# Optimization experiments

Measured on AMD Instinct MI355X. Metric: run time of the kernel, lower is better.

Reference implementation:

```python
"""Hybrid decoder trunk: 4 interleaved layers (MLA, RWKV-7, MLA, RWKV-7), each a single SiLU-gated mixer sub-layer with a 4-head memory cross-attention head group.

Inputs:  x (BATCH, SEQ, D_MODEL) float32, mem (BATCH, 256, D_MODEL) float32,
         positions (BATCH, SEQ) int32 plus per-layer parameters.
Output:  (BATCH, SEQ, D_MODEL) float32, after the final RMSNorm.
"""
import jax
import jax.numpy as jnp
from jax import lax

D_MODEL = 1024
BATCH = 4
SEQ = 8192
DEPTH = 4

N_MEM = 256
X_HEADS = 4
X_HEAD_DIM = 128
X_WIDTH = X_HEADS * X_HEAD_DIM
MLA_HEADS = 12
QK_NOPE = 128
QK_ROPE = 64
V_HEAD = 128
Q_LORA = 384
KV_LORA = 256
ROPE_THETA = 10000.0
MIX_WIDTH = MLA_HEADS * V_HEAD
INNER = MIX_WIDTH + X_WIDTH
RWKV_HEAD = 64
RWKV_HEADS = MIX_WIDTH // RWKV_HEAD
DECAY_LORA = 64
ICLR_LORA = 64
GN_EPS = 64e-5
NORM_EPS = 1e-6
Q_BLOCK = 128
N_MIXERS = 2
N_MLA = (DEPTH + 1) // 2
N_RWKV = DEPTH // 2
MLA_IN = Q_LORA + KV_LORA + QK_ROPE + X_WIDTH + INNER
RWKV_SHIFT = 3 * MIX_WIDTH + DECAY_LORA + ICLR_LORA
RWKV_IN = RWKV_SHIFT + X_WIDTH + INNER


def split_cols(u, sizes):
    out, start = [], 0
    for n in sizes:
        out.append(u[..., start:start + n])
        start += n
    return out


def rmsnorm(x, g):
    xf = x.astype(jnp.float32)
    y = xf * lax.rsqrt(jnp.mean(xf * xf, axis=-1, keepdims=True) + NORM_EPS)
    return (y * g.astype(jnp.float32)).astype(x.dtype)


def rope_tables(positions):
    inv_freq = ROPE_THETA ** (-jnp.arange(0, QK_ROPE, 2, dtype=jnp.float32) / QK_ROPE)
    ang = positions.astype(jnp.float32)[..., None] * inv_freq
    return jnp.cos(ang), jnp.sin(ang)


def apply_rope(x, cos, sin):
    cos = cos.astype(x.dtype)
    sin = sin.astype(x.dtype)
    x1, x2 = x[..., 0::2], x[..., 1::2]
    return jnp.stack([x1 * cos - x2 * sin, x1 * sin + x2 * cos], axis=-1).reshape(x.shape)


def causal_block_attention(q_nope, q_rope, k_nope, k_rope, v):
    B, S, H, _ = q_nope.shape
    n_blocks = S // Q_BLOCK
    scale = (QK_NOPE + QK_ROPE) ** -0.5
    key_idx = jnp.arange(S)

    def to_blocks(t):
        return jnp.moveaxis(t.reshape(B, n_blocks, Q_BLOCK, *t.shape[2:]), 1, 0)

    def one_block(args):
        qn, qr, blk = args
        s = (jnp.einsum('bqhd,bkhd->bhqk', qn, k_nope)
             + jnp.einsum('bqhr,bkr->bhqk', qr, k_rope)).astype(jnp.float32) * scale
        q_idx = blk * Q_BLOCK + jnp.arange(Q_BLOCK)
        s = jnp.where(key_idx[None, :] <= q_idx[:, None], s, -jnp.inf)
        p = jax.nn.softmax(s, axis=-1).astype(v.dtype)
        return jnp.einsum('bhqk,bkhd->bqhd', p, v)

    out = lax.map(one_block, (to_blocks(q_nope), to_blocks(q_rope), jnp.arange(n_blocks)))
    return jnp.moveaxis(out, 0, 1).reshape(B, S, H * V_HEAD)


def mla_mixer(c_q, c_kv, k_rope_raw, cos, sin, q_norm_g, kv_norm_g, w_uq, w_ukv):
    B, S, _ = c_q.shape
    q = (rmsnorm(c_q, q_norm_g) @ w_uq).reshape(B, S, MLA_HEADS, QK_NOPE + QK_ROPE)
    q_nope = q[..., :QK_NOPE]
    q_rope = apply_rope(q[..., QK_NOPE:], cos[:, :, None, :], sin[:, :, None, :])
    kv = (rmsnorm(c_kv, kv_norm_g) @ w_ukv).reshape(B, S, MLA_HEADS, QK_NOPE + V_HEAD)
    k_nope, v = kv[..., :QK_NOPE], kv[..., QK_NOPE:]
    k_rope = apply_rope(k_rope_raw, cos, sin)
    return causal_block_attention(q_nope, q_rope, k_nope, k_rope, v)


def rwkv7_scan(r, w, k, v, kk, a):
    B, S, H, N = r.shape

    def step(state, inp):
        r_t, w_t, k_t, v_t, kk_t, a_t = inp
        sa = jnp.einsum('bhvk,bhk->bhv', state, -kk_t)
        state = (state * w_t[:, :, None, :]
                 + sa[..., None] * (kk_t * a_t)[:, :, None, :]
                 + v_t[..., None] * k_t[:, :, None, :])
        return state, jnp.einsum('bhvk,bhk->bhv', state, r_t)

    xs = tuple(jnp.moveaxis(t, 1, 0) for t in (r, w, k, v, kk, a))
    _, y = lax.scan(step, jnp.zeros((B, H, N, N), jnp.float32), xs)
    return jnp.moveaxis(y, 0, 1)


def rwkv7_mixer(u_shift, mu, w0, w2, a0, a2, k_k, k_a, r_k, gn_w, gn_b):
    B, S, _ = u_shift.shape
    f32 = jnp.float32
    u = u_shift.astype(f32)
    u_prev = jnp.pad(u[:, :-1], ((0, 0), (1, 0), (0, 0)))
    u = u + (u_prev - u) * mu.astype(f32)
    r, k, v, wd, ad = split_cols(u, (MIX_WIDTH, MIX_WIDTH, MIX_WIDTH, DECAY_LORA, ICLR_LORA))
    w = -jax.nn.softplus(-(w0.astype(f32) + jnp.tanh(wd) @ w2.astype(f32))) - 0.5
    decay = jnp.exp(-jnp.exp(w))
    a = jax.nn.sigmoid(a0.astype(f32) + ad @ a2.astype(f32))

    def heads(t):
        return t.reshape(B, S, RWKV_HEADS, RWKV_HEAD)

    kk = heads(k * k_k.astype(f32))
    kk = kk / jnp.maximum(jnp.linalg.norm(kk, axis=-1, keepdims=True), 1e-12)
    k = k * (1.0 + (a - 1.0) * k_a.astype(f32))
    r, decay, k, v, a = heads(r), heads(decay), heads(k), heads(v), heads(a)
    y = rwkv7_scan(r, decay, k, v, kk, a)
    mean = jnp.mean(y, axis=-1, keepdims=True)
    var = jnp.mean(jnp.square(y - mean), axis=-1, keepdims=True)
    y = (y - mean) * lax.rsqrt(var + GN_EPS)
    y = y * gn_w.astype(f32).reshape(RWKV_HEADS, RWKV_HEAD) + gn_b.astype(f32).reshape(RWKV_HEADS, RWKV_HEAD)
    bonus = jnp.sum(r * k * r_k.astype(f32).reshape(RWKV_HEADS, RWKV_HEAD), axis=-1, keepdims=True) * v
    return (y + bonus).reshape(B, S, MIX_WIDTH).astype(u_shift.dtype)


def memory_attention(q, mem_k, mem_v):
    B, S = q.shape[:2]
    s = jnp.einsum('bshd,bmhd->bhsm', q, mem_k).astype(jnp.float32) * X_HEAD_DIM ** -0.5
    p = jax.nn.softmax(s, axis=-1).astype(mem_v.dtype)
    return jnp.einsum('bhsm,bmhd->bshd', p, mem_v).reshape(B, S, X_WIDTH)


def setup_inputs(seed: int = 0) -> dict:
    key = jax.random.key(seed)
    ks = iter(jax.random.split(key, 32))

    def nrm(shape, scale):
        return scale * jax.random.normal(next(ks), shape, jnp.float32)

    def gain(shape):
        return 1.0 + nrm(shape, 0.02)

    def unif(shape, lo, hi):
        return jax.random.uniform(next(ks), shape, jnp.float32, lo, hi)

    x = nrm((BATCH, SEQ, D_MODEL), 1.0)
    mem = nrm((BATCH, N_MEM, D_MODEL), 1.0)
    offset = jax.random.randint(next(ks), (BATCH, 1), 0, 4096, dtype=jnp.int32)
    positions = (offset + jnp.arange(SEQ, dtype=jnp.int32)[None, :]).astype(jnp.int32)
    return {
        'x': x,
        'mem': mem,
        'positions': positions,
        'norm_g': gain((DEPTH, D_MODEL)),
        'mem_norm_g': gain((DEPTH, D_MODEL)),
        'w_mem_kv': nrm((DEPTH, D_MODEL, 2 * X_WIDTH), D_MODEL ** -0.5),
        'w_in_mla': nrm((N_MLA, D_MODEL, MLA_IN), D_MODEL ** -0.5),
        'mla_q_norm_g': gain((N_MLA, Q_LORA)),
        'mla_kv_norm_g': gain((N_MLA, KV_LORA)),
        'mla_w_uq': nrm((N_MLA, Q_LORA, MLA_HEADS * (QK_NOPE + QK_ROPE)), Q_LORA ** -0.5),
        'mla_w_ukv': nrm((N_MLA, KV_LORA, MLA_HEADS * (QK_NOPE + V_HEAD)), KV_LORA ** -0.5),
        'w_in_rwkv': nrm((N_RWKV, D_MODEL, RWKV_IN), D_MODEL ** -0.5),
        'rwkv_mu': unif((N_RWKV, RWKV_SHIFT), 0.0, 1.0),
        'rwkv_w0': unif((N_RWKV, MIX_WIDTH), -6.0, -1.0),
        'rwkv_w2': nrm((N_RWKV, DECAY_LORA, MIX_WIDTH), 0.1 * DECAY_LORA ** -0.5),
        'rwkv_a0': nrm((N_RWKV, MIX_WIDTH), 0.1),
        'rwkv_a2': nrm((N_RWKV, ICLR_LORA, MIX_WIDTH), 0.1 * ICLR_LORA ** -0.5),
        'rwkv_k_k': 0.85 + nrm((N_RWKV, MIX_WIDTH), 0.02),
        'rwkv_k_a': gain((N_RWKV, MIX_WIDTH)),
        'rwkv_r_k': nrm((N_RWKV, MIX_WIDTH), 0.1),
        'rwkv_gn_w': gain((N_RWKV, MIX_WIDTH)),
        'rwkv_gn_b': nrm((N_RWKV, MIX_WIDTH), 0.02),
        'w_out': nrm((DEPTH, INNER, D_MODEL), INNER ** -0.5),
        'final_g': gain((D_MODEL,)),
    }


def reference(x, mem, positions, norm_g, mem_norm_g, w_mem_kv, w_in_mla, mla_q_norm_g,
              mla_kv_norm_g, mla_w_uq, mla_w_ukv, w_in_rwkv, rwkv_mu, rwkv_w0, rwkv_w2,
              rwkv_a0, rwkv_a2, rwkv_k_k, rwkv_k_a, rwkv_r_k, rwkv_gn_w, rwkv_gn_b,
              w_out, final_g):
    B, S, _ = x.shape
    M = mem.shape[1]
    cos, sin = rope_tables(positions)
    for i in range(DEPTH):
        h = rmsnorm(x, norm_g[i])
        m = rmsnorm(mem, mem_norm_g[i])
        mem_k, mem_v = split_cols(m @ w_mem_kv[i], (X_WIDTH, X_WIDTH))
        mem_k = mem_k.reshape(B, M, X_HEADS, X_HEAD_DIM)
        mem_v = mem_v.reshape(B, M, X_HEADS, X_HEAD_DIM)
        j = i // N_MIXERS
        if i % N_MIXERS == 0:
            u = h @ w_in_mla[j]
            c_q, c_kv, k_rope_raw, q_mem, gate = split_cols(
                u, (Q_LORA, KV_LORA, QK_ROPE, X_WIDTH, INNER))
            mix = mla_mixer(c_q, c_kv, k_rope_raw, cos, sin, mla_q_norm_g[j],
                            mla_kv_norm_g[j], mla_w_uq[j], mla_w_ukv[j])
        else:
            u = h @ w_in_rwkv[j]
            u_shift, q_mem, gate = split_cols(u, (RWKV_SHIFT, X_WIDTH, INNER))
            mix = rwkv7_mixer(u_shift, rwkv_mu[j], rwkv_w0[j], rwkv_w2[j], rwkv_a0[j],
                              rwkv_a2[j], rwkv_k_k[j], rwkv_k_a[j], rwkv_r_k[j],
                              rwkv_gn_w[j], rwkv_gn_b[j])
        mem_out = memory_attention(q_mem.reshape(B, S, X_HEADS, X_HEAD_DIM), mem_k, mem_v)
        y = jnp.concatenate([mix, mem_out], axis=-1) * jax.nn.silu(gate)
        x = x + y @ w_out[i]
    return rmsnorm(x, final_g)
```

## Files before the change

kernel.hip:

```cpp
#include <hip/hip_runtime.h>
#include <hip/hip_cooperative_groups.h>
#include <cstdio>
#include <cstring>
namespace cg = cooperative_groups;

#define PROBE_MASK 0
#define EXTRA_SYNCS 0
#define HYP1 0
#define HYP2 0
#define HYP3 0
#define HYP4 0
#define HYP5 0
#define HYP6 0
#ifndef MULTI_LAUNCH
#define MULTI_LAUNCH 0
#endif

#define DI __device__ __forceinline__
typedef unsigned short u16;
typedef __attribute__((ext_vector_type(8))) short bf16x8;
typedef __attribute__((ext_vector_type(16))) float f32x16;
typedef __attribute__((ext_vector_type(2))) __bf16 bf2_t;
typedef __attribute__((ext_vector_type(2))) float f2_t;
typedef __attribute__((ext_vector_type(4))) unsigned u32x4;
typedef __attribute__((ext_vector_type(2))) unsigned u32x2;
#define MFMA32(a, b, c) __builtin_amdgcn_mfma_f32_32x32x16_bf16((a), (b), (c), 0, 0, 0)

constexpr int SEQ = 8192, TC = 16384;
constexpr int LDU_M = 3264, LDU_R = 7296;
constexpr int M_CQ = 0, M_CKV = 384, M_KR = 640, M_QM = 704, M_GATE = 1216;
constexpr int R_R = 0, R_K = 1536, R_V = 3072, R_WD = 4608, R_AD = 4672, R_QM = 4736, R_GATE = 5248;
constexpr int SHIFTW = 4736;

constexpr size_t OFF_WT_MEMKV = 0;
constexpr size_t OFF_WT_INMLA = OFF_WT_MEMKV + 4ull * 1024 * 1024 * 2;
constexpr size_t OFF_WT_UQ    = OFF_WT_INMLA + 2ull * 3328 * 1024 * 2;
constexpr size_t OFF_WT_UKV   = OFF_WT_UQ + 2ull * 2304 * 384 * 2;
constexpr size_t OFF_WT_INRW  = OFF_WT_UKV + 2ull * 3072 * 256 * 2;
constexpr size_t OFF_WT_OUT   = OFF_WT_INRW + 2ull * 7296 * 1024 * 2;
constexpr size_t OFF_MEMH     = OFF_WT_OUT + 4ull * 1024 * 2048 * 2;
constexpr size_t OFF_MEMK     = OFF_MEMH + 4ull * 1024 * 1024 * 2;
constexpr size_t OFF_MEMVT    = OFF_MEMK + 4ull * 4 * 4 * 256 * 128 * 2;
constexpr size_t OFF_COS      = OFF_MEMVT + 4ull * 4 * 4 * 256 * 128 * 2;
constexpr size_t OFF_SIN      = OFF_COS + 32768ull * 32 * 4;
constexpr size_t OFF_CNT      = OFF_SIN + 32768ull * 32 * 4;
constexpr size_t OFF_BAR      = OFF_CNT + 4096;
constexpr size_t OFF_STATE    = OFF_BAR + 256;
constexpr size_t OFF_BND      = OFF_STATE + 96ull * 4096 * 4;
constexpr size_t OFF_H        = OFF_BND + 5ull * 4736 * 2 + 128;
constexpr size_t OFF_R        = OFF_H + 16384ull * 1024 * 2;
constexpr size_t OFF_U        = OFF_R;
constexpr size_t OFF_Q        = OFF_R + 16384ull * 3264 * 2;
constexpr size_t OFF_K        = OFF_Q + 2ull * 12 * 8192 * 192 * 2;
constexpr size_t OFF_VT       = OFF_K + 2ull * 12 * 8192 * 192 * 2;
constexpr size_t OFF_YR       = OFF_R + 16384ull * 7296 * 2;
constexpr size_t OFF_BV       = OFF_YR + 16384ull * 1536 * 2;
constexpr size_t OFF_ST       = OFF_BV + 16384ull * 1536 * 2;
constexpr size_t OFF_BS       = OFF_ST + 16384ull * 24 * 4 * 4;
constexpr size_t WS_NEED      = OFF_BS + 16384ull * 24 * 4;

constexpr int SMEM_BYTES = 110592;

struct Params {
  const float *x, *mem; const int* pos;
  const float *norm_g, *mem_norm_g, *w_mem_kv, *w_in_mla, *q_norm_g, *kv_norm_g, *w_uq, *w_ukv, *w_in_rwkv;
  const float *mu, *w0, *w2, *a0, *a2, *k_k, *k_a, *r_k, *gn_w, *gn_b, *w_out, *final_g;
  float* out; char* ws;
};

DI int otid() { int t = threadIdx.x; asm volatile("" : "+v"(t)); return t; }
DI float bf2f(unsigned v) { return __uint_as_float(v << 16); }
DI unsigned pack2(float a, float b) { f2_t v = {a, b}; bf2_t r = __builtin_convertvector(v, bf2_t); return __builtin_bit_cast(unsigned, r); }
DI u16 f2bf(float a) { return (u16)(pack2(a, 0.f) & 0xffffu); }
DI float ex2(float x) { return __builtin_amdgcn_exp2f(x); }
DI float fexp(float x) { return __builtin_amdgcn_exp2f(x * 1.4426950408889634f); }
DI float frcp(float x) { return __builtin_amdgcn_rcpf(x); }
DI float silu(float g) { return g * frcp(1.f + fexp(-g)); }
DI float wave_sum(float v) { for (int o = 32; o > 0; o >>= 1) v += __shfl_xor(v, o); return v; }
DI int crow(int reg, int h) { return (reg & 3) + 8 * (reg >> 2) + 4 * h; }
DI float dppf(float x, const int ctrl_sel) {
  int xi;
  if (ctrl_sel == 0) xi = __builtin_amdgcn_update_dpp(0, __float_as_int(x), 0xB1, 0xf, 0xf, true);
  else if (ctrl_sel == 1) xi = __builtin_amdgcn_update_dpp(0, __float_as_int(x), 0x4E, 0xf, 0xf, true);
  else xi = __builtin_amdgcn_update_dpp(0, __float_as_int(x), 0x141, 0xf, 0xf, true);
  return __int_as_float(xi);
}
DI float red4(float x) { x += dppf(x, 0); x += dppf(x, 1); return x; }
DI float red8(float x) { x += dppf(x, 0); x += dppf(x, 1); x += dppf(x, 2); return x; }
DI int gtok(bool rw, int c, int lr) { return rw ? ((lr >> 12) * 8192 + c * 4096 + (lr & 4095)) : (c * 16384 + lr); }
DI void unpack8(const uint4& v, float* f) {
  f[0] = bf2f(v.x & 0xffffu); f[1] = bf2f(v.x >> 16); f[2] = bf2f(v.y & 0xffffu); f[3] = bf2f(v.y >> 16);
  f[4] = bf2f(v.z & 0xffffu); f[5] = bf2f(v.z >> 16); f[6] = bf2f(v.w & 0xffffu); f[7] = bf2f(v.w >> 16);
}
DI uint4 pack8(const float* f) { uint4 v; v.x = pack2(f[0], f[1]); v.y = pack2(f[2], f[3]); v.z = pack2(f[4], f[5]); v.w = pack2(f[6], f[7]); return v; }

DI void transpose_tile(const float* __restrict__ src, u16* __restrict__ dst, int K, int N, int tk, int tn, int drow, float* tile) {
  const int tid = otid();
  __syncthreads();
#pragma unroll
  for (int i = 0; i < 4; ++i) {
    int kr = (tid >> 4) + 16 * i, nc = (tid & 15) * 4;
    float4 v = *(const float4*)(src + (size_t)(tk * 64 + kr) * N + tn * 64 + nc);
    tile[kr * 65 + nc] = v.x; tile[kr * 65 + nc + 1] = v.y; tile[kr * 65 + nc + 2] = v.z; tile[kr * 65 + nc + 3] = v.w;
  }
  __syncthreads();
#pragma unroll
  for (int i = 0; i < 2; ++i) {
    int n = (tid >> 3) + 32 * i, kc = (tid & 7) * 8;
    float f[8];
#pragma unroll
    for (int e = 0; e < 8; ++e) f[e] = tile[(kc + e) * 65 + n];
    *(uint4*)(dst + (size_t)(drow + n) * K + tk * 64 + kc) = pack8(f);
  }
}

DI void rms_row_bf16(const float* __restrict__ src, const float* __restrict__ g, u16* __restrict__ dst, int lane) {
  float4 v[4]; float ss = 0.f;
#pragma unroll
  for (int i = 0; i < 4; ++i) { v[i] = *(const float4*)(src + i * 256 + lane * 4); ss += v[i].x * v[i].x + v[i].y * v[i].y + v[i].z * v[i].z + v[i].w * v[i].w; }
  ss = wave_sum(ss);
  float rs = rsqrtf(ss * (1.f / 1024.f) + 1e-6f);
#pragma unroll
  for (int i = 0; i < 4; ++i) {
    float4 gg = *(const float4*)(g + i * 256 + lane * 4);
    uint2 o; o.x = pack2(v[i].x * rs * gg.x, v[i].y * rs * gg.y); o.y = pack2(v[i].z * rs * gg.z, v[i].w * rs * gg.w);
    *(uint2*)(dst + i * 256 + lane * 4) = o;
  }
}

DI void phase_prep(const Params& p, char* smem) {
  const int tid = otid(), G = gridDim.x, bid = blockIdx.x;
  char* ws = p.ws;
  if (bid == 0) for (int i = tid; i < 1024; i += 256) ((int*)(ws + OFF_CNT))[i] = 0;
  float* tile = (float*)smem;
  for (int g0 = bid; g0 < 9168; g0 += G) {
    int g = g0;
    const float* src = nullptr; u16* dst = nullptr; int K = 0, N = 0; size_t dstr = 0; bool ukv = false;
    if (g < 1024) { src = p.w_mem_kv; dst = (u16*)(ws + OFF_WT_MEMKV); K = 1024; N = 1024; dstr = 1024ull * 1024; }
    else if ((g -= 1024) < 1632) { src = p.w_in_mla; dst = (u16*)(ws + OFF_WT_INMLA); K = 1024; N = 3264; dstr = 3328ull * 1024; }
    else if ((g -= 1632) < 432) { src = p.w_uq; dst = (u16*)(ws + OFF_WT_UQ); K = 384; N = 2304; dstr = 2304ull * 384; }
    else if ((g -= 432) < 384) { src = p.w_ukv; dst = (u16*)(ws + OFF_WT_UKV); K = 256; N = 3072; dstr = 3072ull * 256; ukv = true; }
    else if ((g -= 384) < 3648) { src = p.w_in_rwkv; dst = (u16*)(ws + OFF_WT_INRW); K = 1024; N = 7296; dstr = 7296ull * 1024; }
    else { g -= 3648; src = p.w_out; dst = (u16*)(ws + OFF_WT_OUT); K = 2048; N = 1024; dstr = 1024ull * 2048; }
    int ntn = N >> 6, per = (K >> 6) * ntn;
// ... 606 lines not shown
      for (int kk = 0; kk < 4; ++kk) {
        if (kk < 3) {
#pragma unroll
          for (int dt = 0; dt < 4; ++dt) va[(kk + 1) & 1][dt] = *(const bf16x8*)(v0 + (32 * dt) * 72 + 16 * (kk + 1));
        }
        __builtin_amdgcn_sched_barrier(0);
#pragma unroll
        for (int dt = 0; dt < 4; ++dt) o[dt] = MFMA32(va[kk & 1][dt], pf[kk], o[dt]);
        __builtin_amdgcn_sched_barrier(0);
      }
    }
    __syncthreads();
  };
  for (int kt4 = 0; kt4 < nktp; kt4 += 4) {
    body(kt4 + 0, kstB, vstB, sa0, sa1, sb0, sb1); body(kt4 + 1, kstA, vstA, sb0, sb1, sa0, sa1);
    body(kt4 + 2, kstB, vstB, sa0, sa1, sb0, sb1); body(kt4 + 3, kstA, vstA, sb0, sb1, sa0, sa1);
  }
  const float lt = l + __shfl_xor(l, 32);
  const float inv = 1.f / lt;
  if (dry) return;
  u16* yrow = Yp + (size_t)(32 * w + r) * ldy;
#pragma unroll
  for (int dt = 0; dt < 4; ++dt)
#pragma unroll
    for (int g = 0; g < 4; ++g) {
      const int d = 32 * dt + 8 * g + 4 * h;
      uint2 gv = *(const uint2*)(yrow + d);
      float g0 = bf2f(gv.x & 0xffffu), g1 = bf2f(gv.x >> 16), g2 = bf2f(gv.y & 0xffffu), g3 = bf2f(gv.y >> 16);
      uint2 ov;
      ov.x = pack2(o[dt][4 * g] * inv * silu(g0), o[dt][4 * g + 1] * inv * silu(g1));
      ov.y = pack2(o[dt][4 * g + 2] * inv * silu(g2), o[dt][4 * g + 3] * inv * silu(g3));
      *(uint2*)(yrow + d) = ov;
    }
}

DI void memattn_item(const Params& p, int L, int c, int item, char* smem, bool dry) {
  const bool rw = L & 1;
  const int ldu = rw ? LDU_R : LDU_M, oq = rw ? R_QM : M_QM, og = rw ? R_GATE : M_GATE;
  const int tile = item >> 2, xh = item & 3;
  const int b = gtok(rw, c, tile * 128) >> 13;
  u16* U = (u16*)(p.ws + OFF_U);
  const u16* MK = (const u16*)(p.ws + OFF_MEMK) + (size_t)((L * 4 + b) * 4 + xh) * 256 * 128;
  const u16* MV = (const u16*)(p.ws + OFF_MEMVT) + (size_t)((L * 4 + b) * 4 + xh) * 128 * 256;
  attn_item<128>(U + (size_t)tile * 128 * ldu + oq + xh * 128, ldu, MK, MV, 256, 4, 0, false,
                 0.08838834764831845f * 1.4426950408889634f, U + (size_t)tile * 128 * ldu + og + 1536 + xh * 128, ldu, smem, dry);
}

DI void phase_attn(const Params& p, int L, int c, char* smem, int* s_item, bool dry) {
  int* cnt = (int*)(p.ws + OFF_CNT) + 64 + ((L * 2 + c) * 2 + (dry ? 1 : 0)) * 16;
  u16* U = (u16*)(p.ws + OFF_U);
  const u16* Q = (const u16*)(p.ws + OFF_Q); const u16* Kb = (const u16*)(p.ws + OFF_K); const u16* Vt = (const u16*)(p.ws + OFF_VT);
  const int xcc = (int)(__builtin_amdgcn_s_getreg((3 << 11) | 20) & 7u);
  for (int k = 0; k < 8; ++k) {
    const int x = (xcc + k) & 7;
    for (;;) {
      __syncthreads();
      if (otid() == 0) *s_item = atomicAdd(cnt + x, 1);
      __syncthreads();
      const int item = *s_item;
      if (item >= 192) break;
      const int qt = 63 - (item & 63), bh = 3 * x + (item >> 6);
      const int lb = bh / 12, head = bh - lb * 12;
      const int q0 = qt * 128;
      attn_item_c<192>(Q + ((size_t)(lb * 12 + head) * 8192 + q0) * 192, 192, Kb + (size_t)(lb * 12 + head) * 8192 * 192,
                     Vt + (size_t)(lb * 12 + head) * 128 * 8192, 8192, 2 * (qt + 1), q0,
                     0.07216878364870323f * 1.4426950408889634f,
                     U + (size_t)(lb * 8192 + q0) * LDU_M + M_GATE + head * 128, LDU_M, smem, dry);
    }
  }
  for (;;) {
    __syncthreads();
    if (otid() == 0) *s_item = atomicAdd(cnt + 8, 1);
    __syncthreads();
    const int item = *s_item;
    if (item >= 512) break;
    memattn_item(p, L, c, item, smem, dry);
  }
}

DI void scan_item(const Params& p, int L, int c, int item, char* smem, bool dry) {
  const int tid = otid(), w = tid >> 6, lane = tid & 63, r = lane & 31, h = lane >> 5;
  const int j = L >> 1;
  const int b = item / 48, rem = item - b * 48, head = rem >> 1, half = rem & 1;
  float* PA  = (float*)smem;
  float* Vst = PA + 32 * 5 * 64;
  float* Yst = Vst + 32 * 32;
  float* PRM = Yst + 32 * 32;
  float* BON = PRM + 10 * 64;
  u16* A1  = (u16*)(BON + 32);
  u16* W2t = A1 + 2 * 32 * 72;
  float* LO  = (float*)(W2t + 2 * 64 * 72);
  const u16* U = (const u16*)(p.ws + OFF_U);
  const u16* BND = (const u16*)(p.ws + OFF_BND);
  u16* YR = (u16*)(p.ws + OFF_YR); u16* BV = (u16*)(p.ws + OFF_BV);
  float* ST = (float*)(p.ws + OFF_ST); float* BS = (float*)(p.ws + OFF_BS);
  float* STATE = (float*)(p.ws + OFF_STATE);
  __syncthreads();
  if (tid < 64) {
    const float* mu = p.mu + j * SHIFTW;
    const int hc = head * 64 + tid;
    PRM[0 * 64 + tid] = mu[R_R + hc]; PRM[1 * 64 + tid] = mu[R_K + hc]; PRM[2 * 64 + tid] = mu[R_WD + tid]; PRM[3 * 64 + tid] = mu[R_AD + tid];
    PRM[4 * 64 + tid] = p.w0[j * 1536 + hc]; PRM[5 * 64 + tid] = p.a0[j * 1536 + hc]; PRM[6 * 64 + tid] = p.k_k[j * 1536 + hc];
    PRM[7 * 64 + tid] = p.k_a[j * 1536 + hc]; PRM[8 * 64 + tid] = p.r_k[j * 1536 + hc];
    PRM[9 * 64 + tid] = (tid < 32) ? mu[R_V + head * 64 + 32 * half + tid] : 0.f;
  }
  for (int e = tid; e < 8192; e += 256) {
    int arr = e >> 12, jj = (e >> 6) & 63, cc = e & 63;
    const float* src = (arr ? p.a2 : p.w2) + (size_t)j * 64 * 1536;
    W2t[(arr * 64 + cc) * 72 + jj] = f2bf(src[jj * 1536 + head * 64 + cc]);
  }
  const int rowl = lane >> 3, ks = lane & 7, row32 = 8 * w + rowl;
  float S[8];
  {
    float* sp = STATE + ((size_t)((b * 24 + head) * 64 + 32 * half + row32)) * 64 + 8 * ks;
#pragma unroll
    for (int i = 0; i < 8; ++i) S[i] = (c == 0) ? 0.f : sp[i];
  }
  const int tt = tid >> 3, cs = tid & 7;
  uint4 Rr_c, Rr_p, Rk_c, Rk_p, Rw_c, Rw_p, Ra_c, Ra_p, Rv_c, Rv_p;
  const uint4 zero4 = {0u, 0u, 0u, 0u};
  auto load_raw = [&](int tc) {
    const int lr = b * 4096 + tc * 32 + tt;
    const int s = c * 4096 + tc * 32 + tt;
    const u16* cur = U + (size_t)lr * LDU_R;
    const u16* prv = (s == 0) ? (BND + (size_t)4 * SHIFTW) : ((s == 4096 && c == 1) ? (BND + (size_t)b * SHIFTW) : (cur - LDU_R));
    Rr_c = *(const uint4*)(cur + R_R + head * 64 + cs * 8);  Rr_p = *(const uint4*)(prv + R_R + head * 64 + cs * 8);
    Rk_c = *(const uint4*)(cur + R_K + head * 64 + cs * 8);  Rk_p = *(const uint4*)(prv + R_K + head * 64 + cs * 8);
    Rw_c = *(const uint4*)(cur + R_WD + cs * 8);             Rw_p = *(const uint4*)(prv + R_WD + cs * 8);
    Ra_c = *(const uint4*)(cur + R_AD + cs * 8);             Ra_p = *(const uint4*)(prv + R_AD + cs * 8);
    const int vo = R_V + head * 64 + 32 * half + (cs & 3) * 8;
    Rv_c = *(const uint4*)(cur + vo);                        Rv_p = *(const uint4*)(prv + vo);
  };
  uint4 d_y = zero4, d_v = zero4; float d_sm = 0.f, d_sq = 0.f; int d_lr = -1;
  auto flush_out = [&]() {
    if (cs < 4 && !dry && d_lr >= 0) {
      const size_t o = (size_t)d_lr * 1536 + head * 64 + 32 * half + cs * 8;
      *(uint4*)(YR + o) = d_y;
      *(uint4*)(BV + o) = d_v;
      if (cs == 0) {
        float* stp = ST + ((size_t)(d_lr * 24 + head) * 2 + half) * 2;
        stp[0] = d_sm; stp[1] = d_sq;
      }
    }
  };
  load_raw(0);
  __syncthreads();
  for (int tc = 0; tc < 128; ++tc) {
    const int lr = b * 4096 + tc * 32 + tt;
    float rm[8], km[8];
    {
      float cu[8], pv[8], t8[8];
      unpack8(Rr_c, cu); unpack8(Rr_p, pv);
#pragma unroll
      for (int e = 0; e < 8; ++e) rm[e] = cu[e] + (pv[e] - cu[e]) * PRM[0 * 64 + cs * 8 + e];
      unpack8(Rk_c, cu); unpack8(Rk_p, pv);
#pragma unroll
      for (int e = 0; e < 8; ++e) km[e] = cu[e] + (pv[e] - cu[e]) * PRM[1 * 64 + cs * 8 + e];
      unpack8(Rw_c, cu); unpack8(Rw_p, pv);
#pragma unroll
      for (int e = 0; e < 8; ++e) {
        float xw = cu[e] + (pv[e] - cu[e]) * PRM[2 * 64 + cs * 8 + e];
        float ee = ex2(xw * 2.8853900817779268f);
        t8[e] = 1.f - 2.f * frcp(ee + 1.f);
      }
      *(uint4*)(A1 + (0 * 32 + tt) * 72 + cs * 8) = pack8(t8);
      unpack8(Ra_c, cu); unpack8(Ra_p, pv);
#pragma unroll
      for (int e = 0; e < 8; ++e) t8[e] = cu[e] + (pv[e] - cu[e]) * PRM[3 * 64 + cs * 8 + e];
      *(uint4*)(A1 + (1 * 32 + tt) * 72 + cs * 8) = pack8(t8);
      unpack8(Rv_c, cu); unpack8(Rv_p, pv);
      if (cs < 4) {
#pragma unroll
        for (int e = 0; e < 8; ++e) Vst[tt * 32 + cs * 8 + e] = cu[e] + (pv[e] - cu[e]) * PRM[9 * 64 + cs * 8 + e];
      }
    }
    __syncthreads();
    {
      const int arr = w >> 1, nt = w & 1;
      f32x16 acc;
#pragma unroll
      for (int e = 0; e < 16; ++e) acc[e] = 0.f;
#pragma unroll
      for (int k4 = 0; k4 < 4; ++k4) {
        bf16x8 a = *(const bf16x8*)(A1 + (arr * 32 + r) * 72 + 16 * k4 + 8 * h);
        bf16x8 bw = *(const bf16x8*)(W2t + (arr * 64 + 32 * nt + r) * 72 + 16 * k4 + 8 * h);
        acc = MFMA32(a, bw, acc);
      }
#pragma unroll
      for (int e = 0; e < 16; ++e) LO[(arr * 32 + crow(e, h)) * 64 + 32 * nt + r] = acc[e];
    }
    __syncthreads();
    float lw[8], la[8];
    {
      float4 t0 = *(const float4*)(LO + (0 * 32 + tt) * 64 + cs * 8), t1 = *(const float4*)(LO + (0 * 32 + tt) * 64 + cs * 8 + 4);
      lw[0] = t0.x; lw[1] = t0.y; lw[2] = t0.z; lw[3] = t0.w; lw[4] = t1.x; lw[5] = t1.y; lw[6] = t1.z; lw[7] = t1.w;
      t0 = *(const float4*)(LO + (1 * 32 + tt) * 64 + cs * 8); t1 = *(const float4*)(LO + (1 * 32 + tt) * 64 + cs * 8 + 4);
      la[0] = t0.x; la[1] = t0.y; la[2] = t0.z; la[3] = t0.w; la[4] = t1.x; la[5] = t1.y; la[6] = t1.z; la[7] = t1.w;
    }
    {
      float dec[8], kk[8], av[8], kp[8];
      float ssq = 0.f, bon = 0.f;
#pragma unroll
      for (int e = 0; e < 8; ++e) {
        const int ch = cs * 8 + e;
        const float sg = frcp(1.f + fexp(-(lw[e] + PRM[4 * 64 + ch])));
        dec[e] = ex2(-0.8750340f * sg);
        float a = frcp(1.f + fexp(-(la[e] + PRM[5 * 64 + ch])));
        av[e] = a;
        kk[e] = km[e] * PRM[6 * 64 + ch];
        ssq += kk[e] * kk[e];
        kp[e] = km[e] * (1.f + (a - 1.f) * PRM[7 * 64 + ch]);
        bon += rm[e] * kp[e] * PRM[8 * 64 + ch];
      }
      ssq = red8(ssq); bon = red8(bon);
      const float inv = 1.f / fmaxf(sqrtf(ssq), 1e-12f);
      float nk[8], bb[8];
#pragma unroll
      for (int e = 0; e < 8; ++e) { float kn = kk[e] * inv; nk[e] = -kn; bb[e] = kn * av[e]; }
      float* pa = PA + tt * 320 + cs * 8;
      *(float4*)(pa) = make_float4(dec[0], dec[1], dec[2], dec[3]); *(float4*)(pa + 4) = make_float4(dec[4], dec[5], dec[6], dec[7]);
      *(float4*)(pa + 64) = make_float4(nk[0], nk[1], nk[2], nk[3]); *(float4*)(pa + 68) = make_float4(nk[4], nk[5], nk[6], nk[7]);
      *(float4*)(pa + 128) = make_float4(bb[0], bb[1], bb[2], bb[3]); *(float4*)(pa + 132) = make_float4(bb[4], bb[5], bb[6], bb[7]);
      *(float4*)(pa + 192) = make_float4(kp[0], kp[1], kp[2], kp[3]); *(float4*)(pa + 196) = make_float4(kp[4], kp[5], kp[6], kp[7]);
      *(float4*)(pa + 256) = make_float4(rm[0], rm[1], rm[2], rm[3]); *(float4*)(pa + 260) = make_float4(rm[4], rm[5], rm[6], rm[7]);
      if (cs == 0) BON[tt] = bon;
    }
    __syncthreads();
    if (tc + 1 < 128) load_raw(tc + 1);
    flush_out();
    {
      const float* pa0 = PA + ks * 8;
      const float* vs0 = Vst + row32;
      float4 d0 = *(const float4*)(pa0), d1 = *(const float4*)(pa0 + 4);
      float4 n0 = *(const float4*)(pa0 + 64), n1 = *(const float4*)(pa0 + 68);
      float4 b0 = *(const float4*)(pa0 + 128), b1 = *(const float4*)(pa0 + 132);
      float4 k0 = *(const float4*)(pa0 + 192), k1 = *(const float4*)(pa0 + 196);
      float4 r0 = *(const float4*)(pa0 + 256), r1 = *(const float4*)(pa0 + 260);
      float vv = vs0[0];
#pragma unroll 4
      for (int t = 0; t < 32; ++t) {
        const float* pa = pa0 + (t + 1) * 320;
        const float4 xd0 = *(const float4*)(pa), xd1 = *(const float4*)(pa + 4);
        const float4 xn0 = *(const float4*)(pa + 64), xn1 = *(const float4*)(pa + 68);
        const float4 xb0 = *(const float4*)(pa + 128), xb1 = *(const float4*)(pa + 132);
        const float4 xk0 = *(const float4*)(pa + 192), xk1 = *(const float4*)(pa + 196);
        const float4 xr0 = *(const float4*)(pa + 256), xr1 = *(const float4*)(pa + 260);
        const float xvv = vs0[(t + 1) * 32];
        __builtin_amdgcn_sched_barrier(0);
        float sa0 = S[0] * n0.x, sa1 = S[1] * n0.y;
        sa0 = fmaf(S[2], n0.z, sa0); sa1 = fmaf(S[3], n0.w, sa1);
        sa0 = fmaf(S[4], n1.x, sa0); sa1 = fmaf(S[5], n1.y, sa1);
        sa0 = fmaf(S[6], n1.z, sa0); sa1 = fmaf(S[7], n1.w, sa1);
        float sa = red8(sa0 + sa1);
        S[0] = fmaf(sa, b0.x, fmaf(S[0], d0.x, vv * k0.x)); S[1] = fmaf(sa, b0.y, fmaf(S[1], d0.y, vv * k0.y));
        S[2] = fmaf(sa, b0.z, fmaf(S[2], d0.z, vv * k0.z)); S[3] = fmaf(sa, b0.w, fmaf(S[3], d0.w, vv * k0.w));
        S[4] = fmaf(sa, b1.x, fmaf(S[4], d1.x, vv * k1.x)); S[5] = fmaf(sa, b1.y, fmaf(S[5], d1.y, vv * k1.y));
        S[6] = fmaf(sa, b1.z, fmaf(S[6], d1.z, vv * k1.z)); S[7] = fmaf(sa, b1.w, fmaf(S[7], d1.w, vv * k1.w));
        float y0 = S[0] * r0.x, y1 = S[1] * r0.y;
        y0 = fmaf(S[2], r0.z, y0); y1 = fmaf(S[3], r0.w, y1);
        y0 = fmaf(S[4], r1.x, y0); y1 = fmaf(S[5], r1.y, y1);
        y0 = fmaf(S[6], r1.z, y0); y1 = fmaf(S[7], r1.w, y1);
        float y = red8(y0 + y1);
        if (ks == 0) Yst[t * 32 + row32] = y;

        d0 = xd0; d1 = xd1; n0 = xn0; n1 = xn1; b0 = xb0; b1 = xb1; k0 = xk0; k1 = xk1; r0 = xr0; r1 = xr1; vv = xvv;
      }
    }
    __syncthreads();
    {
      const int c4 = cs & 3;
      float y8[8], v8[8];
      float4 t0 = *(const float4*)(Yst + tt * 32 + c4 * 8), t1 = *(const float4*)(Yst + tt * 32 + c4 * 8 + 4);
      y8[0] = t0.x; y8[1] = t0.y; y8[2] = t0.z; y8[3] = t0.w; y8[4] = t1.x; y8[5] = t1.y; y8[6] = t1.z; y8[7] = t1.w;
      float sm = 0.f, sq = 0.f;
#pragma unroll
      for (int e = 0; e < 8; ++e) { sm += y8[e]; sq += y8[e] * y8[e]; }
      sm = red4(sm); sq = red4(sq);
      const float bon = BON[tt];
      t0 = *(const float4*)(Vst + tt * 32 + c4 * 8); t1 = *(const float4*)(Vst + tt * 32 + c4 * 8 + 4);
      v8[0] = t0.x * bon; v8[1] = t0.y * bon; v8[2] = t0.z * bon; v8[3] = t0.w * bon; v8[4] = t1.x * bon; v8[5] = t1.y * bon; v8[6] = t1.z * bon; v8[7] = t1.w * bon;
      d_y = pack8(y8); d_v = pack8(v8); d_sm = sm; d_sq = sq; d_lr = lr;
    }
  }
  flush_out();
  if (c == 0 && !dry) {
    float* sp = STATE + ((size_t)((b * 24 + head) * 64 + 32 * half + row32)) * 64 + 8 * ks;
#pragma unroll
    for (int i = 0; i < 8; ++i) sp[i] = S[i];
  }
}

DI void phase_scan(const Params& p, int L, int c, char* smem, int* s_item, bool dry) {
  for (int item = blockIdx.x; item < 192; item += gridDim.x) scan_item(p, L, c, item, smem, dry);
  int* cnt = (int*)(p.ws + OFF_CNT) + 64 + ((L * 2 + c) * 2 + (dry ? 1 : 0)) * 16 + 8;
  for (;;) {
    __syncthreads();
    if (otid() == 0) *s_item = atomicAdd(cnt, 1);
    __syncthreads();
    const int item = *s_item;
    if (item >= 512) break;
    memattn_item(p, L, c, item, smem, dry);
  }
}

DI void phase_finalize(const Params& p, int L, int c, bool dry) {
  const int j = L >> 1;
  u16* U = (u16*)(p.ws + OFF_U);
  const u16* YR = (const u16*)(p.ws + OFF_YR); const u16* BV = (const u16*)(p.ws + OFF_BV);
  const float* ST = (const float*)(p.ws + OFF_ST);
  const int G = gridDim.x;
  for (int idx = blockIdx.x * 256 + otid(); idx < TC * 192; idx += G * 256) {
    const int lr = idx / 192, c8 = idx - lr * 192, ch0 = c8 * 8, head = ch0 >> 6;
    const float4 st = *(const float4*)(ST + (size_t)(lr * 24 + head) * 4);
    const float mean = (st.x + st.z) * (1.f / 64.f);
    const float var = (st.y + st.w) * (1.f / 64.f) - mean * mean;
    const float rstd = rsqrtf(fmaxf(var, 0.f) + 64e-5f);
    float y[8], bv[8], g[8], o[8];
    unpack8(*(const uint4*)(YR + (size_t)lr * 1536 + ch0), y);
    unpack8(*(const uint4*)(BV + (size_t)lr * 1536 + ch0), bv);
    u16* gp = U + (size_t)lr * LDU_R + R_GATE + ch0;
    unpack8(*(const uint4*)gp, g);
    const float* gw = p.gn_w + j * 1536 + ch0; const float* gb = p.gn_b + j * 1536 + ch0;
#pragma unroll
    for (int e = 0; e < 8; ++e) o[e] = ((y[e] - mean) * rstd * gw[e] + gb[e] + bv[e]) * silu(g[e]);
    if (!dry) *(uint4*)gp = pack8(o);
  }
  if (c == 0) {
    u16* BND = (u16*)(p.ws + OFF_BND);
    for (int idx = blockIdx.x * 256 + otid(); idx < 4 * (SHIFTW / 8); idx += G * 256) {
      const int b = idx / (SHIFTW / 8), cc = idx - b * (SHIFTW / 8);
      *(uint4*)(BND + (size_t)b * SHIFTW + cc * 8) = *(const uint4*)(U + (size_t)(b * 4096 + 4095) * LDU_R + cc * 8);
    }
  }
}

enum { PH_PREP = 0, PH_NORM, PH_GEMM_IN, PH_KVPREP, PH_GEMM_UP, PH_ATTN, PH_SCAN, PH_FINALIZE, PH_GEMM_OUT, PH_FINAL };
constexpr int NSTEPS = 42;

DI void decode_step(int step, int& ph, int& L, int& c) {
  if (step == 0) { ph = PH_PREP; L = 0; c = 0; return; }
  if (step == NSTEPS - 1) { ph = PH_FINAL; L = 0; c = 0; return; }
  int s = step - 1;
  int pr = s / 20, rem = s - pr * 20;
  if (rem < 11) {
    L = 2 * pr;
    int k;
    if (rem < 6) { c = 0; k = rem; } else { c = 1; k = rem - 5; }
    ph = (k == 0) ? PH_NORM : (k == 1) ? PH_GEMM_IN : (k == 2) ? PH_KVPREP : (k == 3) ? PH_GEMM_UP : (k == 4) ? PH_ATTN : PH_GEMM_OUT;
  } else {
    rem -= 11; L = 2 * pr + 1;
    int k;
    if (rem < 5) { c = 0; k = rem; } else { c = 1; k = rem - 4; }
    ph = (k == 0) ? PH_NORM : (k == 1) ? PH_GEMM_IN : (k == 2) ? PH_SCAN : (k == 3) ? PH_FINALIZE : PH_GEMM_OUT;
  }
}

DI void run_step(const Params& p, int ph, int L, int c, char* smem, int* s_item, bool dry_in, int vt) {
  const bool dry = dry_in && !(HYP5 && (ph == PH_GEMM_IN || ph == PH_GEMM_UP));
  char* ws = p.ws;
  const bool rw = L & 1;
  const int j = L >> 1;
  switch (ph) {
    case PH_PREP: phase_prep(p, smem); break;
    case PH_NORM:
      phase_norm(p, L, c);
// ... 127 lines not shown
```

Measured before the change: 12.39 ms.

## Software-pipeline RWKV scan: overlap next chunk prep with current recurrence

The RWKV-7 scan loop used to run each 32-token chunk as a strict sequence: load, prepare, LoRA MFMA, decay/key math, then the serial recurrence. Now the preparation of chunk tc+1 (and the global loads for tc+2) is split into stages interleaved with four 8-step slices of the serial recurrence of chunk tc. The goal is to hide the preprocessing and global-load latency behind the latency-bound state update. This needs double-buffered PA/Yst and triple-buffered Vst/BON in shared memory, so SMEM_BYTES grows from 110592 to 149504. On the last chunks the code also runs extra speculative loads and prep work past the end.

```diff
diff --git a/kernel.hip b/kernel.hip
--- a/kernel.hip
+++ b/kernel.hip
@@ -59,7 +59,7 @@
 constexpr size_t OFF_BS       = OFF_ST + 16384ull * 24 * 4 * 4;
 constexpr size_t WS_NEED      = OFF_BS + 16384ull * 24 * 4;
 
-constexpr int SMEM_BYTES = 110592;
+constexpr int SMEM_BYTES = 149504;
 
 struct Params {
   const float *x, *mem; const int* pos;
@@ -832,18 +832,18 @@
   const int tid = otid(), w = tid >> 6, lane = tid & 63, r = lane & 31, h = lane >> 5;
   const int j = L >> 1;
   const int b = item / 48, rem = item - b * 48, head = rem >> 1, half = rem & 1;
-  float* PA  = (float*)smem;
-  float* Vst = PA + 32 * 5 * 64;
-  float* Yst = Vst + 32 * 32;
-  float* PRM = Yst + 32 * 32;
-  float* BON = PRM + 10 * 64;
-  u16* A1  = (u16*)(BON + 32);
+  float* PAb  = (float*)smem;
+  float* Vstb = PAb + 2 * 10240;
+  float* Ystb = Vstb + 3 * 1024;
+  float* PRM  = Ystb + 2 * 1024;
+  float* BONb = PRM + 10 * 64;
+  u16* A1  = (u16*)(BONb + 96);
   u16* W2t = A1 + 2 * 32 * 72;
   float* LO  = (float*)(W2t + 2 * 64 * 72);
   const u16* U = (const u16*)(p.ws + OFF_U);
   const u16* BND = (const u16*)(p.ws + OFF_BND);
   u16* YR = (u16*)(p.ws + OFF_YR); u16* BV = (u16*)(p.ws + OFF_BV);
-  float* ST = (float*)(p.ws + OFF_ST); float* BS = (float*)(p.ws + OFF_BS);
+  float* ST = (float*)(p.ws + OFF_ST);
   float* STATE = (float*)(p.ws + OFF_STATE);
   __syncthreads();
   if (tid < 64) {
@@ -866,7 +866,7 @@
 #pragma unroll
     for (int i = 0; i < 8; ++i) S[i] = (c == 0) ? 0.f : sp[i];
   }
-  const int tt = tid >> 3, cs = tid & 7;
+  const int tt = tid >> 3, cs = tid & 7, c4 = cs & 3;
   uint4 Rr_c, Rr_p, Rk_c, Rk_p, Rw_c, Rw_p, Ra_c, Ra_p, Rv_c, Rv_p;
   const uint4 zero4 = {0u, 0u, 0u, 0u};
   auto load_raw = [&](int tc) {
@@ -878,7 +878,7 @@
     Rk_c = *(const uint4*)(cur + R_K + head * 64 + cs * 8);  Rk_p = *(const uint4*)(prv + R_K + head * 64 + cs * 8);
     Rw_c = *(const uint4*)(cur + R_WD + cs * 8);             Rw_p = *(const uint4*)(prv + R_WD + cs * 8);
     Ra_c = *(const uint4*)(cur + R_AD + cs * 8);             Ra_p = *(const uint4*)(prv + R_AD + cs * 8);
-    const int vo = R_V + head * 64 + 32 * half + (cs & 3) * 8;
+    const int vo = R_V + head * 64 + 32 * half + c4 * 8;
     Rv_c = *(const uint4*)(cur + vo);                        Rv_p = *(const uint4*)(prv + vo);
   };
   uint4 d_y = zero4, d_v = zero4; float d_sm = 0.f, d_sq = 0.f; int d_lr = -1;
@@ -893,53 +893,49 @@
       }
     }
   };
-  load_raw(0);
-  __syncthreads();
-  for (int tc = 0; tc < 128; ++tc) {
-    const int lr = b * 4096 + tc * 32 + tt;
-    float rm[8], km[8];
-    {
-      float cu[8], pv[8], t8[8];
-      unpack8(Rr_c, cu); unpack8(Rr_p, pv);
-#pragma unroll
-      for (int e = 0; e < 8; ++e) rm[e] = cu[e] + (pv[e] - cu[e]) * PRM[0 * 64 + cs * 8 + e];
-      unpack8(Rk_c, cu); unpack8(Rk_p, pv);
-#pragma unroll
-      for (int e = 0; e < 8; ++e) km[e] = cu[e] + (pv[e] - cu[e]) * PRM[1 * 64 + cs * 8 + e];
-      unpack8(Rw_c, cu); unpack8(Rw_p, pv);
-#pragma unroll
-      for (int e = 0; e < 8; ++e) {
-        float xw = cu[e] + (pv[e] - cu[e]) * PRM[2 * 64 + cs * 8 + e];
-        float ee = ex2(xw * 2.8853900817779268f);
-        t8[e] = 1.f - 2.f * frcp(ee + 1.f);
-      }
-      *(uint4*)(A1 + (0 * 32 + tt) * 72 + cs * 8) = pack8(t8);
-      unpack8(Ra_c, cu); unpack8(Ra_p, pv);
-#pragma unroll
-      for (int e = 0; e < 8; ++e) t8[e] = cu[e] + (pv[e] - cu[e]) * PRM[3 * 64 + cs * 8 + e];
-      *(uint4*)(A1 + (1 * 32 + tt) * 72 + cs * 8) = pack8(t8);
-      unpack8(Rv_c, cu); unpack8(Rv_p, pv);
-      if (cs < 4) {
-#pragma unroll
-        for (int e = 0; e < 8; ++e) Vst[tt * 32 + cs * 8 + e] = cu[e] + (pv[e] - cu[e]) * PRM[9 * 64 + cs * 8 + e];
-      }
-    }
-    __syncthreads();
-    {
-      const int arr = w >> 1, nt = w & 1;
-      f32x16 acc;
-#pragma unroll
-      for (int e = 0; e < 16; ++e) acc[e] = 0.f;
-#pragma unroll
-      for (int k4 = 0; k4 < 4; ++k4) {
-        bf16x8 a = *(const bf16x8*)(A1 + (arr * 32 + r) * 72 + 16 * k4 + 8 * h);
-        bf16x8 bw = *(const bf16x8*)(W2t + (arr * 64 + 32 * nt + r) * 72 + 16 * k4 + 8 * h);
-        acc = MFMA32(a, bw, acc);
-      }
-#pragma unroll
-      for (int e = 0; e < 16; ++e) LO[(arr * 32 + crow(e, h)) * 64 + 32 * nt + r] = acc[e];
-    }
-    __syncthreads();
+  float rm[8], km[8];
+  auto prep1 = [&](float* Vst) {
+    float cu[8], pv[8], t8[8];
+    unpack8(Rr_c, cu); unpack8(Rr_p, pv);
+#pragma unroll
+    for (int e = 0; e < 8; ++e) rm[e] = cu[e] + (pv[e] - cu[e]) * PRM[0 * 64 + cs * 8 + e];
+    unpack8(Rk_c, cu); unpack8(Rk_p, pv);
+#pragma unroll
+    for (int e = 0; e < 8; ++e) km[e] = cu[e] + (pv[e] - cu[e]) * PRM[1 * 64 + cs * 8 + e];
+    unpack8(Rw_c, cu); unpack8(Rw_p, pv);
+#pragma unroll
+    for (int e = 0; e < 8; ++e) {
+      float xw = cu[e] + (pv[e] - cu[e]) * PRM[2 * 64 + cs * 8 + e];
+      float ee = ex2(xw * 2.8853900817779268f);
+      t8[e] = 1.f - 2.f * frcp(ee + 1.f);
+    }
+    *(uint4*)(A1 + (0 * 32 + tt) * 72 + cs * 8) = pack8(t8);
+    unpack8(Ra_c, cu); unpack8(Ra_p, pv);
+#pragma unroll
+    for (int e = 0; e < 8; ++e) t8[e] = cu[e] + (pv[e] - cu[e]) * PRM[3 * 64 + cs * 8 + e];
+    *(uint4*)(A1 + (1 * 32 + tt) * 72 + cs * 8) = pack8(t8);
+    unpack8(Rv_c, cu); unpack8(Rv_p, pv);
+    float v8[8];
+#pragma unroll
+    for (int e = 0; e < 8; ++e) v8[e] = cu[e] + (pv[e] - cu[e]) * PRM[9 * 64 + c4 * 8 + e];
+    *(float4*)(Vst + tt * 32 + c4 * 8) = make_float4(v8[0], v8[1], v8[2], v8[3]);
+    *(float4*)(Vst + tt * 32 + c4 * 8 + 4) = make_float4(v8[4], v8[5], v8[6], v8[7]);
+  };
+  auto prep3 = [&]() {
+    const int arr = w >> 1, nt = w & 1;
+    f32x16 acc;
+#pragma unroll
+    for (int e = 0; e < 16; ++e) acc[e] = 0.f;
+#pragma unroll
+    for (int k4 = 0; k4 < 4; ++k4) {
+      bf16x8 a = *(const bf16x8*)(A1 + (arr * 32 + r) * 72 + 16 * k4 + 8 * h);
+      bf16x8 bw = *(const bf16x8*)(W2t + (arr * 64 + 32 * nt + r) * 72 + 16 * k4 + 8 * h);
+      acc = MFMA32(a, bw, acc);
+    }
+#pragma unroll
+    for (int e = 0; e < 16; ++e) LO[(arr * 32 + crow(e, h)) * 64 + 32 * nt + r] = acc[e];
+  };
+  auto prep4 = [&](float* PA, float* BON) {
     float lw[8], la[8];
     {
       float4 t0 = *(const float4*)(LO + (0 * 32 + tt) * 64 + cs * 8), t1 = *(const float4*)(LO + (0 * 32 + tt) * 64 + cs * 8 + 4);
@@ -947,90 +943,115 @@
       t0 = *(const float4*)(LO + (1 * 32 + tt) * 64 + cs * 8); t1 = *(const float4*)(LO + (1 * 32 + tt) * 64 + cs * 8 + 4);
       la[0] = t0.x; la[1] = t0.y; la[2] = t0.z; la[3] = t0.w; la[4] = t1.x; la[5] = t1.y; la[6] = t1.z; la[7] = t1.w;
     }
-    {
-      float dec[8], kk[8], av[8], kp[8];
-      float ssq = 0.f, bon = 0.f;
-#pragma unroll
-      for (int e = 0; e < 8; ++e) {
-        const int ch = cs * 8 + e;
-        const float sg = frcp(1.f + fexp(-(lw[e] + PRM[4 * 64 + ch])));
-        dec[e] = ex2(-0.8750340f * sg);
-        float a = frcp(1.f + fexp(-(la[e] + PRM[5 * 64 + ch])));
-        av[e] = a;
-        kk[e] = km[e] * PRM[6 * 64 + ch];
-        ssq += kk[e] * kk[e];
-        kp[e] = km[e] * (1.f + (a - 1.f) * PRM[7 * 64 + ch]);
-        bon += rm[e] * kp[e] * PRM[8 * 64 + ch];
-      }
-      ssq = red8(ssq); bon = red8(bon);
-      const float inv = 1.f / fmaxf(sqrtf(ssq), 1e-12f);
-      float nk[8], bb[8];
-#pragma unroll
-      for (int e = 0; e < 8; ++e) { float kn = kk[e] * inv; nk[e] = -kn; bb[e] = kn * av[e]; }
-      float* pa = PA + tt * 320 + cs * 8;
-      *(float4*)(pa) = make_float4(dec[0], dec[1], dec[2], dec[3]); *(float4*)(pa + 4) = make_float4(dec[4], dec[5], dec[6], dec[7]);
-      *(float4*)(pa + 64) = make_float4(nk[0], nk[1], nk[2], nk[3]); *(float4*)(pa + 68) = make_float4(nk[4], nk[5], nk[6], nk[7]);
-      *(float4*)(pa + 128) = make_float4(bb[0], bb[1], bb[2], bb[3]); *(float4*)(pa + 132) = make_float4(bb[4], bb[5], bb[6], bb[7]);
-      *(float4*)(pa + 192) = make_float4(kp[0], kp[1], kp[2], kp[3]); *(float4*)(pa + 196) = make_float4(kp[4], kp[5], kp[6], kp[7]);
-      *(float4*)(pa + 256) = make_float4(rm[0], rm[1], rm[2], rm[3]); *(float4*)(pa + 260) = make_float4(rm[4], rm[5], rm[6], rm[7]);
-      if (cs == 0) BON[tt] = bon;
-    }
+    float dec[8], kk[8], av[8], kp[8];
+    float ssq = 0.f, bon = 0.f;
+#pragma unroll
+    for (int e = 0; e < 8; ++e) {
+      const int ch = cs * 8 + e;
+      const float sg = frcp(1.f + fexp(-(lw[e] + PRM[4 * 64 + ch])));
+      dec[e] = ex2(-0.8750340f * sg);
+      float a = frcp(1.f + fexp(-(la[e] + PRM[5 * 64 + ch])));
+      av[e] = a;
+      kk[e] = km[e] * PRM[6 * 64 + ch];
+      ssq += kk[e] * kk[e];
+      kp[e] = km[e] * (1.f + (a - 1.f) * PRM[7 * 64 + ch]);
+      bon += rm[e] * kp[e] * PRM[8 * 64 + ch];
+    }
+    ssq = red8(ssq); bon = red8(bon);
+    const float inv = 1.f / fmaxf(sqrtf(ssq), 1e-12f);
+    float nk[8], bb[8];
+#pragma unroll
+    for (int e = 0; e < 8; ++e) { float kn = kk[e] * inv; nk[e] = -kn; bb[e] = kn * av[e]; }
+    float* pa = PA + tt * 320 + cs * 8;
+    *(float4*)(pa) = make_float4(dec[0], dec[1], dec[2], dec[3]); *(float4*)(pa + 4) = make_float4(dec[4], dec[5], dec[6], dec[7]);
+    *(float4*)(pa + 64) = make_float4(nk[0], nk[1], nk[2], nk[3]); *(float4*)(pa + 68) = make_float4(nk[4], nk[5], nk[6], nk[7]);
+    *(float4*)(pa + 128) = make_float4(bb[0], bb[1], bb[2], bb[3]); *(float4*)(pa + 132) = make_float4(bb[4], bb[5], bb[6], bb[7]);
+    *(float4*)(pa + 192) = make_float4(kp[0], kp[1], kp[2], kp[3]); *(float4*)(pa + 196) = make_float4(kp[4], kp[5], kp[6], kp[7]);
+    *(float4*)(pa + 256) = make_float4(rm[0], rm[1], rm[2], rm[3]); *(float4*)(pa + 260) = make_float4(rm[4], rm[5], rm[6], rm[7]);
+    BON[tt] = bon;
+  };
+  float4 d0, d1, n0, n1, b0, b1, k0, k1, r0, r1; float vv;
+  auto step_load = [&](const float* PA, const float* Vst, int t) {
+    const float* pa = PA + t * 320 + ks * 8;
+    d0 = *(const float4*)(pa); d1 = *(const float4*)(pa + 4);
+    n0 = *(const float4*)(pa + 64); n1 = *(const float4*)(pa + 68);
+    b0 = *(const float4*)(pa + 128); b1 = *(const float4*)(pa + 132);
+    k0 = *(const float4*)(pa + 192); k1 = *(const float4*)(pa + 196);
+    r0 = *(const float4*)(pa + 256); r1 = *(const float4*)(pa + 260);
+    vv = Vst[t * 32 + row32];
+  };
+  auto steps8 = [&](const float* PA, const float* Vst, float* Yst, int t0) {
+#pragma unroll
+    for (int t8 = 0; t8 < 8; ++t8) {
+      const int t = t0 + t8;
+      const float* pa = PA + (t + 1) * 320 + ks * 8;
+      const float4 xd0 = *(const float4*)(pa), xd1 = *(const float4*)(pa + 4);
+      const float4 xn0 = *(const float4*)(pa + 64), xn1 = *(const float4*)(pa + 68);
+      const float4 xb0 = *(const float4*)(pa + 128), xb1 = *(const float4*)(pa + 132);
+      const float4 xk0 = *(const float4*)(pa + 192), xk1 = *(const float4*)(pa + 196);
+      const float4 xr0 = *(const float4*)(pa + 256), xr1 = *(const float4*)(pa + 260);
+      const float xvv = Vst[(t + 1) * 32 + row32];
+      float sa0 = S[0] * n0.x, sa1 = S[1] * n0.y;
+      sa0 = fmaf(S[2], n0.z, sa0); sa1 = fmaf(S[3], n0.w, sa1);
+      sa0 = fmaf(S[4], n1.x, sa0); sa1 = fmaf(S[5], n1.y, sa1);
+      sa0 = fmaf(S[6], n1.z, sa0); sa1 = fmaf(S[7], n1.w, sa1);
+      float sa = red8(sa0 + sa1);
+      S[0] = fmaf(sa, b0.x, fmaf(S[0], d0.x, vv * k0.x)); S[1] = fmaf(sa, b0.y, fmaf(S[1], d0.y, vv * k0.y));
+      S[2] = fmaf(sa, b0.z, fmaf(S[2], d0.z, vv * k0.z)); S[3] = fmaf(sa, b0.w, fmaf(S[3], d0.w, vv * k0.w));
+      S[4] = fmaf(sa, b1.x, fmaf(S[4], d1.x, vv * k1.x)); S[5] = fmaf(sa, b1.y, fmaf(S[5], d1.y, vv * k1.y));
+      S[6] = fmaf(sa, b1.z, fmaf(S[6], d1.z, vv * k1.z)); S[7] = fmaf(sa, b1.w, fmaf(S[7], d1.w, vv * k1.w));
+      float y0 = S[0] * r0.x, y1 = S[1] * r0.y;
+      y0 = fmaf(S[2], r0.z, y0); y1 = fmaf(S[3], r0.w, y1);
+      y0 = fmaf(S[4], r1.x, y0); y1 = fmaf(S[5], r1.y, y1);
+      y0 = fmaf(S[6], r1.z, y0); y1 = fmaf(S[7], r1.w, y1);
+      float y = red8(y0 + y1);
+      Yst[t * 32 + row32] = y;
+      d0 = xd0; d1 = xd1; n0 = xn0; n1 = xn1; b0 = xb0; b1 = xb1; k0 = xk0; k1 = xk1; r0 = xr0; r1 = xr1; vv = xvv;
+    }
+  };
+  load_raw(0);
+  prep1(Vstb);
+  __syncthreads();
+  prep3();
+  load_raw(1);
+  __syncthreads();
+  prep4(PAb, BONb);
+  __syncthreads();
+  int v3 = 0;
+  for (int tc = 0; tc < 128; ++tc) {
+    const int lr = b * 4096 + tc * 32 + tt;
+    const int v3n = (v3 == 2) ? 0 : v3 + 1;
+    float* PAc = PAb + (tc & 1) * 10240;        float* PAn = PAb + ((tc + 1) & 1) * 10240;
+    float* Vc = Vstb + v3 * 1024;               float* Vn = Vstb + v3n * 1024;
+    float* Bc = BONb + v3 * 32;                 float* Bn = BONb + v3n * 32;
+    float* Yc = Ystb + (tc & 1) * 1024;
+    step_load(PAc, Vc, 0);
+    prep1(Vn);
+    steps8(PAc, Vc, Yc, 0);
     __syncthreads();
-    if (tc + 1 < 128) load_raw(tc + 1);
+    prep3();
+    steps8(PAc, Vc, Yc, 8);
+    __syncthreads();
+    prep4(PAn, Bn);
+    steps8(PAc, Vc, Yc, 16);
+    load_raw(tc + 2);
     flush_out();
-    {
-      const float* pa0 = PA + ks * 8;
-      const float* vs0 = Vst + row32;
-      float4 d0 = *(const float4*)(pa0), d1 = *(const float4*)(pa0 + 4);
-      float4 n0 = *(const float4*)(pa0 + 64), n1 = *(const float4*)(pa0 + 68);
-      float4 b0 = *(const float4*)(pa0 + 128), b1 = *(const float4*)(pa0 + 132);
-      float4 k0 = *(const float4*)(pa0 + 192), k1 = *(const float4*)(pa0 + 196);
-      float4 r0 = *(const float4*)(pa0 + 256), r1 = *(const float4*)(pa0 + 260);
-      float vv = vs0[0];
-#pragma unroll 4
-      for (int t = 0; t < 32; ++t) {
-        const float* pa = pa0 + (t + 1) * 320;
-        const float4 xd0 = *(const float4*)(pa), xd1 = *(const float4*)(pa + 4);
-        const float4 xn0 = *(const float4*)(pa + 64), xn1 = *(const float4*)(pa + 68);
-        const float4 xb0 = *(const float4*)(pa + 128), xb1 = *(const float4*)(pa + 132);
-        const float4 xk0 = *(const float4*)(pa + 192), xk1 = *(const float4*)(pa + 196);
-        const float4 xr0 = *(const float4*)(pa + 256), xr1 = *(const float4*)(pa + 260);
-        const float xvv = vs0[(t + 1) * 32];
-        __builtin_amdgcn_sched_barrier(0);
-        float sa0 = S[0] * n0.x, sa1 = S[1] * n0.y;
-        sa0 = fmaf(S[2], n0.z, sa0); sa1 = fmaf(S[3], n0.w, sa1);
-        sa0 = fmaf(S[4], n1.x, sa0); sa1 = fmaf(S[5], n1.y, sa1);
-        sa0 = fmaf(S[6], n1.z, sa0); sa1 = fmaf(S[7], n1.w, sa1);
-        float sa = red8(sa0 + sa1);
-        S[0] = fmaf(sa, b0.x, fmaf(S[0], d0.x, vv * k0.x)); S[1] = fmaf(sa, b0.y, fmaf(S[1], d0.y, vv * k0.y));
-        S[2] = fmaf(sa, b0.z, fmaf(S[2], d0.z, vv * k0.z)); S[3] = fmaf(sa, b0.w, fmaf(S[3], d0.w, vv * k0.w));
-        S[4] = fmaf(sa, b1.x, fmaf(S[4], d1.x, vv * k1.x)); S[5] = fmaf(sa, b1.y, fmaf(S[5], d1.y, vv * k1.y));
-        S[6] = fmaf(sa, b1.z, fmaf(S[6], d1.z, vv * k1.z)); S[7] = fmaf(sa, b1.w, fmaf(S[7], d1.w, vv * k1.w));
-        float y0 = S[0] * r0.x, y1 = S[1] * r0.y;
-        y0 = fmaf(S[2], r0.z, y0); y1 = fmaf(S[3], r0.w, y1);
-        y0 = fmaf(S[4], r1.x, y0); y1 = fmaf(S[5], r1.y, y1);
-        y0 = fmaf(S[6], r1.z, y0); y1 = fmaf(S[7], r1.w, y1);
-        float y = red8(y0 + y1);
-        if (ks == 0) Yst[t * 32 + row32] = y;
-
-        d0 = xd0; d1 = xd1; n0 = xn0; n1 = xn1; b0 = xb0; b1 = xb1; k0 = xk0; k1 = xk1; r0 = xr0; r1 = xr1; vv = xvv;
-      }
-    }
+    steps8(PAc, Vc, Yc, 24);
     __syncthreads();
     {
-      const int c4 = cs & 3;
       float y8[8], v8[8];
-      float4 t0 = *(const float4*)(Yst + tt * 32 + c4 * 8), t1 = *(const float4*)(Yst + tt * 32 + c4 * 8 + 4);
+      float4 t0 = *(const float4*)(Yc + tt * 32 + c4 * 8), t1 = *(const float4*)(Yc + tt * 32 + c4 * 8 + 4);
       y8[0] = t0.x; y8[1] = t0.y; y8[2] = t0.z; y8[3] = t0.w; y8[4] = t1.x; y8[5] = t1.y; y8[6] = t1.z; y8[7] = t1.w;
       float sm = 0.f, sq = 0.f;
 #pragma unroll
       for (int e = 0; e < 8; ++e) { sm += y8[e]; sq += y8[e] * y8[e]; }
       sm = red4(sm); sq = red4(sq);
-      const float bon = BON[tt];
-      t0 = *(const float4*)(Vst + tt * 32 + c4 * 8); t1 = *(const float4*)(Vst + tt * 32 + c4 * 8 + 4);
+      const float bon = Bc[tt];
+      t0 = *(const float4*)(Vc + tt * 32 + c4 * 8); t1 = *(const float4*)(Vc + tt * 32 + c4 * 8 + 4);
       v8[0] = t0.x * bon; v8[1] = t0.y * bon; v8[2] = t0.z * bon; v8[3] = t0.w * bon; v8[4] = t1.x * bon; v8[5] = t1.y * bon; v8[6] = t1.z * bon; v8[7] = t1.w * bon;
       d_y = pack8(y8); d_v = pack8(v8); d_sm = sm; d_sq = sq; d_lr = lr;
     }
+    v3 = v3n;
   }
   flush_out();
   if (c == 0 && !dry) {
```

Result: no change. 12.21 ms (-1.5%).
